# Kernel optimization log

Measured on AMD Instinct MI355X. Metric: run time of the kernel, lower is better.

The kernel has to match this reference:

```python
"""Hybrid diffusion / flow-matching backbone: 4 interleaved layers over latent tokens plus an un-noised context prefix.

Inputs:
  x      (BATCH, SEQ, D_MODEL)     noisy latent tokens on a grid of width GRID_W (row = t // GRID_W, col = t % GRID_W)
  c      (BATCH, D_MODEL)          per-sample conditioning vector (timestep embedding + pooled condition)
  ctx    (BATCH, CTX_LEN, D_MODEL) context tokens (no grid, no position)
  c_ctx  (D_MODEL,)                learned conditioning vector for context tokens
  plus all per-layer weights.
Output:
  (BATCH, SEQ, D_MODEL) latent stream after the final RMSNorm.

Layer i uses token mixer (i mod 3): 0 = short gated convolution, 1 = grouped-query attention with
qk-RMSNorm and 2-D axial rotary, 2 = multi-head latent attention with a decoupled 2-D rotary key.
Every layer is followed by a SwiGLU FFN. All sub-layers: pre-RMSNorm + adaLN shift/scale/gate.
Context and latent tokens share every layer weight; context reads only context, latents read
context + latents (one softmax over [context keys ; latent keys]).
"""
import jax, jax.numpy as jnp
from jax import lax

D_MODEL = 1024
BATCH = 8
SEQ = 2048
DEPTH = 4

GRID_W = 64
CTX_LEN = 256
N_MIXERS = 3
Q_BLOCK = 128
ROPE_THETA = 10000.0
EPS = 1e-6
N_MOD = 6
FFN_HIDDEN = -(-(8 * D_MODEL) // (3 * 256)) * 256
CONV_WIDTH = 3
GQA_HEAD_DIM = 128
GQA_HEADS = D_MODEL // GQA_HEAD_DIM
GQA_KV_HEADS = max(GQA_HEADS // 4, 1)
GQA_GROUP = GQA_HEADS // GQA_KV_HEADS
GQA_SCALE = GQA_HEAD_DIM ** -0.5
MLA_HEADS = D_MODEL // 128
MLA_NOPE = 128
MLA_ROPE = 64
MLA_V = 128
MLA_KV_RANK = D_MODEL // 4
MLA_Q_RANK = 3 * MLA_KV_RANK
MLA_SCALE = (MLA_NOPE + MLA_ROPE) ** -0.5
N_A = (DEPTH + 2) // 3
N_B = (DEPTH + 1) // 3
N_C = DEPTH // 3


def rmsnorm(x, g):
    x32 = x.astype(jnp.float32)
    y = x32 * lax.rsqrt(jnp.mean(x32 * x32, axis=-1, keepdims=True) + EPS)
    return (y * g.astype(jnp.float32)).astype(x.dtype)


def modulation(cond_act, w, b):
    m = cond_act @ w + b
    return jnp.split(m[:, None, :], N_MOD, axis=-1)


def modulate(x, g, shift, scale):
    return rmsnorm(x, g) * (1 + scale) + shift


def swiglu(h, w1, w3, w2):
    return (jax.nn.silu(h @ w1) * (h @ w3)) @ w2


def axial_angles(rows, cols, rot_dim):
    n = rot_dim // 4
    freqs = ROPE_THETA ** (-jnp.arange(n, dtype=jnp.float32) / n)
    return jnp.concatenate([rows[:, None] * freqs, cols[:, None] * freqs], axis=-1)


def apply_rope(x, ang):
    half = ang.shape[-1]
    shape = (1, ang.shape[0]) + (1,) * (x.ndim - 3) + (half,)
    cos = jnp.cos(ang).reshape(shape)
    sin = jnp.sin(ang).reshape(shape)
    x32 = x.astype(jnp.float32)
    x1, x2 = x32[..., :half], x32[..., half:]
    return jnp.concatenate([x1 * cos - x2 * sin, x1 * sin + x2 * cos], axis=-1).astype(x.dtype)


def attend(q, k, v, scale):
    s = jnp.einsum('bqkgd,btkd->bkgqt', q, k, preferred_element_type=jnp.float32) * scale
    p = jax.nn.softmax(s, axis=-1).astype(v.dtype)
    return jnp.einsum('bkgqt,btkd->bqkgd', p, v)


def blocked_attend(q, k, v, scale):
    B, S = q.shape[0], q.shape[1]
    nb = S // Q_BLOCK
    qb = jnp.moveaxis(q.reshape((B, nb, Q_BLOCK) + q.shape[2:]), 1, 0)
    out = lax.map(lambda qq: attend(qq, k, v, scale), qb)
    out = jnp.moveaxis(out, 0, 1)
    return out.reshape((B, S) + out.shape[3:])


def short_conv_mixer(h, w_in, conv_w, w_out):
    S = h.shape[1]
    b_gate, c_gate, xv = jnp.split(h @ w_in, 3, axis=-1)
    pad = CONV_WIDTH // 2
    u = jnp.pad(c_gate * xv, ((0, 0), (pad, pad), (0, 0)))
    z = u[:, 0:S] * conv_w[0]
    for k in range(1, CONV_WIDTH):
        z = z + u[:, k:k + S] * conv_w[k]
    return (b_gate * z) @ w_out


def gqa_mixer(h_ctx, h_lat, wq, wk, wv, q_norm_g, k_norm_g, wo, ang, ctx_out):
    def proj(h):
        B, S, _ = h.shape
        q = (h @ wq).reshape(B, S, GQA_KV_HEADS, GQA_GROUP, GQA_HEAD_DIM)
        k = (h @ wk).reshape(B, S, GQA_KV_HEADS, GQA_HEAD_DIM)
        v = (h @ wv).reshape(B, S, GQA_KV_HEADS, GQA_HEAD_DIM)
        return rmsnorm(q, q_norm_g), rmsnorm(k, k_norm_g), v
    q_c, k_c, v_c = proj(h_ctx)
    q_l, k_l, v_l = proj(h_lat)
    q_l = apply_rope(q_l, ang)
    k_l = apply_rope(k_l, ang)
    k_all = jnp.concatenate([k_c, k_l], axis=1)
    v_all = jnp.concatenate([v_c, v_l], axis=1)
    B, S = h_lat.shape[0], h_lat.shape[1]
    y_l = blocked_attend(q_l, k_all, v_all, GQA_SCALE).reshape(B, S, GQA_HEADS * GQA_HEAD_DIM) @ wo
    y_c = None
    if ctx_out:
        L = h_ctx.shape[1]
        y_c = attend(q_c, k_c, v_c, GQA_SCALE).reshape(B, L, GQA_HEADS * GQA_HEAD_DIM) @ wo
    return y_c, y_l


def mla_project(h, w_dq, q_norm_g, w_uq, w_dkv, kv_norm_g, w_ukv, ang):
    B, S, _ = h.shape
    cq = rmsnorm(h @ w_dq, q_norm_g)
    q = (cq @ w_uq).reshape(B, S, MLA_HEADS, MLA_NOPE + MLA_ROPE)
    q_nope, q_pe = q[..., :MLA_NOPE], q[..., MLA_NOPE:]
    ckv_pe = h @ w_dkv
    ckv = rmsnorm(ckv_pe[..., :MLA_KV_RANK], kv_norm_g)
    k_pe = ckv_pe[..., None, MLA_KV_RANK:]
    kv = (ckv @ w_ukv).reshape(B, S, MLA_HEADS, MLA_NOPE + MLA_V)
    k_nope, v = kv[..., :MLA_NOPE], kv[..., MLA_NOPE:]
    if ang is not None:
        q_pe = apply_rope(q_pe, ang)
        k_pe = apply_rope(k_pe, ang)
    q = jnp.concatenate([q_nope, q_pe], axis=-1)[:, :, :, None, :]
    k = jnp.concatenate([k_nope, jnp.broadcast_to(k_pe, (B, S, MLA_HEADS, MLA_ROPE))], axis=-1)
    return q, k, v


def mla_mixer(h_ctx, h_lat, w_dq, q_norm_g, w_uq, w_dkv, kv_norm_g, w_ukv, wo, ang, ctx_out):
    q_c, k_c, v_c = mla_project(h_ctx, w_dq, q_norm_g, w_uq, w_dkv, kv_norm_g, w_ukv, None)
    q_l, k_l, v_l = mla_project(h_lat, w_dq, q_norm_g, w_uq, w_dkv, kv_norm_g, w_ukv, ang)
    k_all = jnp.concatenate([k_c, k_l], axis=1)
    v_all = jnp.concatenate([v_c, v_l], axis=1)
    B, S = h_lat.shape[0], h_lat.shape[1]
    y_l = blocked_attend(q_l, k_all, v_all, MLA_SCALE).reshape(B, S, MLA_HEADS * MLA_V) @ wo
    y_c = None
    if ctx_out:
        L = h_ctx.shape[1]
        y_c = attend(q_c, k_c, v_c, MLA_SCALE).reshape(B, L, MLA_HEADS * MLA_V) @ wo
    return y_c, y_l


def setup_inputs(seed: int = 0) -> dict:
    key = jax.random.key(seed)
    ks = iter(jax.random.split(key, 40))
    D = D_MODEL
    f32 = jnp.float32

    def w(shape, fan_in, mult=1.0):
        return jax.random.normal(next(ks), shape, f32) * (mult * fan_in ** -0.5)

    def gain(shape):
        return 1.0 + 0.02 * jax.random.normal(next(ks), shape, f32)

    return {
        'x': jax.random.normal(next(ks), (BATCH, SEQ, D), f32),
        'c': jax.random.normal(next(ks), (BATCH, D), f32),
        'ctx': jax.random.normal(next(ks), (BATCH, CTX_LEN, D), f32),
        'c_ctx': jax.random.normal(next(ks), (D,), f32),
        'ada_w': w((DEPTH, D, N_MOD * D), D, 0.5),
        'ada_b': 0.02 * jax.random.normal(next(ks), (DEPTH, N_MOD * D), f32),
        'norm1_g': gain((DEPTH, D)),
        'norm2_g': gain((DEPTH, D)),
        'ffn_w1': w((DEPTH, D, FFN_HIDDEN), D),
        'ffn_w3': w((DEPTH, D, FFN_HIDDEN), D),
        'ffn_w2': w((DEPTH, FFN_HIDDEN, D), FFN_HIDDEN),
        'conv_w_in': w((N_A, D, 3 * D), D),
        'conv_w': w((N_A, CONV_WIDTH, D), CONV_WIDTH),
        'conv_w_out': w((N_A, D, D), D),
        'gqa_wq': w((N_B, D, GQA_HEADS * GQA_HEAD_DIM), D),
        'gqa_wk': w((N_B, D, GQA_KV_HEADS * GQA_HEAD_DIM), D),
        'gqa_wv': w((N_B, D, GQA_KV_HEADS * GQA_HEAD_DIM), D),
        'gqa_q_norm': gain((N_B, GQA_HEAD_DIM)),
        'gqa_k_norm': gain((N_B, GQA_HEAD_DIM)),
        'gqa_wo': w((N_B, GQA_HEADS * GQA_HEAD_DIM, D), GQA_HEADS * GQA_HEAD_DIM),
        'mla_w_dq': w((N_C, D, MLA_Q_RANK), D),
        'mla_q_norm': gain((N_C, MLA_Q_RANK)),
        'mla_w_uq': w((N_C, MLA_Q_RANK, MLA_HEADS * (MLA_NOPE + MLA_ROPE)), MLA_Q_RANK),
        'mla_w_dkv': w((N_C, D, MLA_KV_RANK + MLA_ROPE), D),
        'mla_kv_norm': gain((N_C, MLA_KV_RANK)),
        'mla_w_ukv': w((N_C, MLA_KV_RANK, MLA_HEADS * (MLA_NOPE + MLA_V)), MLA_KV_RANK),
        'mla_wo': w((N_C, MLA_HEADS * MLA_V, D), MLA_HEADS * MLA_V),
        'final_g': gain((D,)),
    }


def reference(x, c, ctx, c_ctx, ada_w, ada_b, norm1_g, norm2_g, ffn_w1, ffn_w3, ffn_w2,
              conv_w_in, conv_w, conv_w_out,
              gqa_wq, gqa_wk, gqa_wv, gqa_q_norm, gqa_k_norm, gqa_wo,
              mla_w_dq, mla_q_norm, mla_w_uq, mla_w_dkv, mla_kv_norm, mla_w_ukv, mla_wo,
              final_g):
    S = x.shape[1]
    ROWS = S // GRID_W
    rows = jnp.repeat(jnp.arange(ROWS, dtype=jnp.float32), GRID_W)
    cols = jnp.tile(jnp.arange(GRID_W, dtype=jnp.float32), ROWS)
    ang_gqa = axial_angles(rows, cols, GQA_HEAD_DIM)
    ang_mla = axial_angles(rows, cols, MLA_ROPE)

    cond_lat = jax.nn.silu(c)
    cond_ctx = jax.nn.silu(c_ctx)[None]

    for i in range(DEPTH):
        kind = i % N_MIXERS
        j = i // N_MIXERS
        ctx_out = i < DEPTH - 1
        sh1, sc1, g1, sh2, sc2, g2 = modulation(cond_lat, ada_w[i], ada_b[i])
        csh1, csc1, cg1, csh2, csc2, cg2 = modulation(cond_ctx, ada_w[i], ada_b[i])

        h_lat = modulate(x, norm1_g[i], sh1, sc1)
        h_ctx = modulate(ctx, norm1_g[i], csh1, csc1) if (ctx_out or kind != 0) else None

        if kind == 0:
            y_lat = short_conv_mixer(h_lat, conv_w_in[j], conv_w[j], conv_w_out[j])
            y_ctx = short_conv_mixer(h_ctx, conv_w_in[j], conv_w[j], conv_w_out[j]) if ctx_out else None
        elif kind == 1:
            y_ctx, y_lat = gqa_mixer(h_ctx, h_lat, gqa_wq[j], gqa_wk[j], gqa_wv[j],
                                     gqa_q_norm[j], gqa_k_norm[j], gqa_wo[j], ang_gqa, ctx_out)
        else:
            y_ctx, y_lat = mla_mixer(h_ctx, h_lat, mla_w_dq[j], mla_q_norm[j], mla_w_uq[j],
                                     mla_w_dkv[j], mla_kv_norm[j], mla_w_ukv[j], mla_wo[j],
                                     ang_mla, ctx_out)

        x = x + g1 * y_lat
        x = x + g2 * swiglu(modulate(x, norm2_g[i], sh2, sc2), ffn_w1[i], ffn_w3[i], ffn_w2[i])
        if ctx_out:
            ctx = ctx + cg1 * y_ctx
            ctx = ctx + cg2 * swiglu(modulate(ctx, norm2_g[i], csh2, csc2), ffn_w1[i], ffn_w3[i], ffn_w2[i])

    return rmsnorm(x, final_g)
```

## Files before the change

### kernel.hip

```cpp
#include <hip/hip_runtime.h>
#include <hip/hip_cooperative_groups.h>
#include <cstdio>
#include <cstdint>
namespace cg = cooperative_groups;

#define LAS __attribute__((address_space(3)))
typedef unsigned short bf16_t;
typedef short bf16x8 __attribute__((ext_vector_type(8)));
typedef short s16x4 __attribute__((ext_vector_type(4)));
typedef float f32x4 __attribute__((ext_vector_type(4)));
typedef float f32x16 __attribute__((ext_vector_type(16)));
typedef unsigned u32x4 __attribute__((ext_vector_type(4)));
typedef unsigned u32x2 __attribute__((ext_vector_type(2)));
#define DI __device__ __forceinline__

constexpr int NB = 8, SEQ = 2048, DM = 1024, CTXL = 256, RPB = SEQ + CTXL  , T = NB * RPB  ;
constexpr int FF = 2816, NMOD = 6 * DM;
constexpr float EPS = 1e-6f;
constexpr int NTHREADS = 512, NWAVES = 8;

constexpr size_t AL(size_t x) { return (x + 255) / 256 * 256; }
constexpr size_t WS_XC = 0;
constexpr size_t WS_MOD = WS_XC + AL((size_t)NB * CTXL * DM * 4);
constexpr size_t WS_RGC = WS_MOD + AL((size_t)4 * 9 * NMOD * 4);
// ... 498 lines not shown
  { auto rr = __builtin_amdgcn_permlane32_swap(__float_as_uint(ps), __float_as_uint(ps), false, false);
    ps = __uint_as_float(rr[0]) + __uint_as_float(rr[1]); }
  l_reg = l_reg * alpha + ps;
#define PK4(P, BASE, OUT) do { unsigned a0 = cvtpk(P[BASE + 0], P[BASE + 1]), a1 = cvtpk(P[BASE + 2], P[BASE + 3]);   \
    unsigned b0 = cvtpk(P[BASE + 4], P[BASE + 5]), b1 = cvtpk(P[BASE + 6], P[BASE + 7]);                              \
    auto r0 = __builtin_amdgcn_permlane32_swap(a0, b0, false, false); auto r1 = __builtin_amdgcn_permlane32_swap(a1, b1, false, false); \
    u32x4 w = {r0[0], r1[0], r0[1], r1[1]}; OUT = *reinterpret_cast<bf16x8*>(&w); } while (0)
  PK4(p0, 0, pa0); PK4(p0, 8, pa1); PK4(p1, 0, pa2); PK4(p1, 8, pa3);
#undef PK4
}
#define KSWZ2(row, colB, RB) ((row) * (RB) + ((colB) ^ (((row) & 7) << 4)))
template <int DQK>
DI void qkt(f32x16& p0, f32x16& p1, const char* Ks, const bf16x8* qr, const char* qx, int r32, int hi) {
  constexpr int RB = DQK * 2;
  p0 = f32x16{}; p1 = f32x16{};
#pragma unroll
  for (int d0 = 0; d0 < DQK / 16; ++d0) { int cb = (d0 * 16 + hi * 8) * 2;
    bf16x8 b0 = *reinterpret_cast<const bf16x8*>(Ks + KSWZ2(r32, cb, RB));
    bf16x8 b1 = *reinterpret_cast<const bf16x8*>(Ks + KSWZ2(32 + r32, cb, RB));
    bf16x8 qf; if (d0 < 8) qf = qr[d0 < 8 ? d0 : 0]; else qf = *reinterpret_cast<const bf16x8*>(qx + (d0 - 8) * 1024);
    p0 = __builtin_amdgcn_mfma_f32_32x32x16_bf16(b0, qf, p0, 0, 0, 0);
    p1 = __builtin_amdgcn_mfma_f32_32x32x16_bf16(b1, qf, p1, 0, 0, 0); }
}
DI int v_st(int k, int c) { const int kk = (k & ~0xC) | ((k & 4) << 1) | ((k & 8) >> 1); return ((kk >> 3) * 4 + (c >> 5)) * 512 + ((kk & 7) * 32 + (c & 31)) * 2; }
DI int v_rd_base(int lane) { return ((lane & 3) << 3) | (((lane >> 2) & 3) << 6) | (((lane >> 4) & 1) << 5) | (((lane >> 5) & 1) << 8); }
constexpr int v_rd_off(int d0, int ks, int half) { return d0 * 512 + ks * 4096 + half * 2048; }
template <int OFF> DI s16x4 tr_read(int vb) {
  s16x4 r; asm volatile("ds_read_b64_tr_b16 %0, %1 offset:%2" : "=&v"(r) : "v"(vb), "i"(OFF) : "memory"); return r;
}
template <int D0> DI void pv_one(f32x16& od, int vb, bf16x8 pa0, bf16x8 pa1, bf16x8 pa2, bf16x8 pa3) {
  const s16x4 l0 = tr_read<v_rd_off(D0, 0, 0)>(vb), h0 = tr_read<v_rd_off(D0, 0, 1)>(vb), l1 = tr_read<v_rd_off(D0, 1, 0)>(vb), h1 = tr_read<v_rd_off(D0, 1, 1)>(vb);
  const s16x4 l2 = tr_read<v_rd_off(D0, 2, 0)>(vb), h2 = tr_read<v_rd_off(D0, 2, 1)>(vb), l3 = tr_read<v_rd_off(D0, 3, 0)>(vb), h3 = tr_read<v_rd_off(D0, 3, 1)>(vb);
  asm volatile("s_waitcnt lgkmcnt(0)" ::: "memory"); SBAR();
#define PK(L, H) (bf16x8){L[0], L[1], L[2], L[3], H[0], H[1], H[2], H[3]}
  od = __builtin_amdgcn_mfma_f32_32x32x16_bf16(pa0, PK(l0, h0), od, 0, 0, 0);
  od = __builtin_amdgcn_mfma_f32_32x32x16_bf16(pa1, PK(l1, h1), od, 0, 0, 0);
  od = __builtin_amdgcn_mfma_f32_32x32x16_bf16(pa2, PK(l2, h2), od, 0, 0, 0);
  od = __builtin_amdgcn_mfma_f32_32x32x16_bf16(pa3, PK(l3, h3), od, 0, 0, 0);
#undef PK
}
DI void pv_d0(f32x16* o, int vb, bf16x8 pa0, bf16x8 pa1, bf16x8 pa2, bf16x8 pa3) {
  pv_one<0>(o[0], vb, pa0, pa1, pa2, pa3); pv_one<1>(o[1], vb, pa0, pa1, pa2, pa3); pv_one<2>(o[2], vb, pa0, pa1, pa2, pa3); pv_one<3>(o[3], vb, pa0, pa1, pa2, pa3);
}

template <int DQK, int LDQ, int LDK, int SDEPTH>
DI void attn_body(const bf16_t* Qb, const bf16_t* Kh, const bf16_t* Vh, const bf16_t* Ph, bf16_t* Ob, int seq, char* lds) {
  constexpr int ND = DQK / 16, KRB = DQK * 2, SHM_K = KVBLK * KRB, LDO = 1024;
  const int tid = otid(), wid = tid >> 6, lane = tid & 63, r32 = lane & 31, hi = lane >> 5;
  char* V_lds = lds; char* K_lds = lds + 2 * SHM_V;
  float* ws = (float*)(lds + 2 * SHM_V + 2 * SHM_K) + wid * 64; float* li_l = ws; float* al_l = ws + 32;
  float m_reg = -1e30f, l_reg = 0; f32x16 o[4] = {}; bf16x8 qr[8];
  const bf16_t* Qw = Qb + (long)(wid * QBLK + r32) * LDQ + hi * 8;
#pragma unroll
  for (int d0 = 0; d0 < 8; ++d0) qr[d0] = __builtin_nontemporal_load(reinterpret_cast<const bf16x8*>(Qw + d0 * 16));
  char* qx = lds + 2 * SHM_V + 2 * SHM_K + NW * 256 + wid * 4096 + lane * 16;
  if constexpr (DQK == 192) {
#pragma unroll
    for (int d0 = 8; d0 < ND; ++d0) *reinterpret_cast<bf16x8*>(qx + (d0 - 8) * 1024) = ld8(Qw + d0 * 16);
    asm volatile("s_waitcnt lgkmcnt(0)" ::: "memory");
  }
  const int sr = tid >> 4, sc = (tid & 15) * 8, vst0 = v_st(sr, sc), vst1 = v_st(32 + sr, sc);
  const int pr = tid >> 3, pc = (tid & 7) * 8;
  const int vb0 = (int)(uintptr_t)V_lds + v_rd_base(lane);
  struct { bf16x8 vs0, vs1, ks0, ks1, ps; } sr_[SDEPTH];
#define SLOAD(i, k0) do { sr_[i].vs0 = ld8(&Vh[(long)((k0) + sr) * LDK + sc]); sr_[i].vs1 = ld8(&Vh[(long)((k0) + 32 + sr) * LDK + sc]); \
    sr_[i].ks0 = ld8(&Kh[(long)((k0) + sr) * LDK + sc]); sr_[i].ks1 = ld8(&Kh[(long)((k0) + 32 + sr) * LDK + sc]);                       \
    if constexpr (DQK == 192) sr_[i].ps = ld8(&Ph[(long)((k0) + pr) * 64 + pc]); } while (0)
#define SWRITE(b, i) do { *(bf16x8*)(V_lds + (b) * SHM_V + vst0) = sr_[i].vs0;          \
    *(bf16x8*)(V_lds + (b) * SHM_V + vst1) = sr_[i].vs1; int kc = sc * 2;               \
    *(bf16x8*)(K_lds + (b) * SHM_K + KSWZ2(sr, kc, KRB)) = sr_[i].ks0;                  \
    *(bf16x8*)(K_lds + (b) * SHM_K + KSWZ2(32 + sr, kc, KRB)) = sr_[i].ks1;             \
    if constexpr (DQK == 192) *(bf16x8*)(K_lds + (b) * SHM_K + KSWZ2(pr, 256 + pc * 2, KRB)) = sr_[i].ps; } while (0)
#define SWAIT() do { if constexpr (SDEPTH == 2) { if constexpr (DQK == 192) asm volatile("s_waitcnt vmcnt(5)" ::: "memory"); else asm volatile("s_waitcnt vmcnt(4)" ::: "memory"); } \
    else asm volatile("s_waitcnt vmcnt(0)" ::: "memory"); } while (0)
#define RESC(a) do { if (__any((a) < 1.f)) { if (hi == 0) al_l[r32] = (a); asm volatile("s_waitcnt lgkmcnt(0)" ::: "memory"); \
    _Pragma("unroll") for (int d = 0; d < 4; ++d) _Pragma("unroll") for (int r = 0; r < 16; ++r) o[d][r] *= al_l[crow(r, hi)]; } } while (0)
  f32x16 pA0, pA1, pB0, pB1; float mnA, mnB, alA, alB; bf16x8 pa0, pa1, pa2, pa3; const int NT = seq / KVBLK;
  constexpr int SE = 0, SO = SDEPTH - 1;
  SLOAD(SE, 0); asm volatile("s_waitcnt vmcnt(0)" ::: "memory"); SWRITE(0, SE); __syncthreads();
  qkt<DQK>(pA0, pA1, K_lds, qr, qx, r32, hi); partialSM<DQK>(pA0, pA1, m_reg, mnA, alA);
  SLOAD(SO, KVBLK); if constexpr (SDEPTH == 2) { if (2 < NT) SLOAD(SE, 2 * KVBLK); }
  SWAIT(); SWRITE(1, SO); __syncthreads();
  for (int j = 1; j + 1 < NT; j += 2) {
    SBAR(); qkt<DQK>(pB0, pB1, K_lds + SHM_K, qr, qx, r32, hi);
    finishSM(pA0, pA1, alA, l_reg, pa0, pa1, pa2, pa3); SBAR();
    SLOAD(SO, (j + SDEPTH) * KVBLK); SBAR();
    pv_d0(o, vb0, pa0, pa1, pa2, pa3); partialSM<DQK>(pB0, pB1, m_reg, mnB, alB);
    __syncthreads(); SWAIT(); SWRITE(0, SE);
    RESC(alB); __syncthreads();
    SBAR(); qkt<DQK>(pA0, pA1, K_lds, qr, qx, r32, hi);
    finishSM(pB0, pB1, alB, l_reg, pa0, pa1, pa2, pa3); SBAR();
    if (SDEPTH == 1 || j + 3 < NT) SLOAD(SE, (j + 1 + SDEPTH) * KVBLK); SBAR();
    pv_d0(o, vb0 + (int)SHM_V, pa0, pa1, pa2, pa3); partialSM<DQK>(pA0, pA1, m_reg, mnA, alA);
    __syncthreads(); SWAIT(); SWRITE(1, SO);
    RESC(alA); __syncthreads();
  }
  SBAR(); qkt<DQK>(pB0, pB1, K_lds + SHM_K, qr, qx, r32, hi);
  finishSM(pA0, pA1, alA, l_reg, pa0, pa1, pa2, pa3); SBAR();
  pv_d0(o, vb0, pa0, pa1, pa2, pa3); partialSM<DQK>(pB0, pB1, m_reg, mnB, alB);
  __syncthreads(); RESC(alB);
  finishSM(pB0, pB1, alB, l_reg, pa0, pa1, pa2, pa3); SBAR();
  pv_d0(o, vb0 + (int)SHM_V, pa0, pa1, pa2, pa3);
  if (hi == 0) li_l[r32] = l_reg; asm volatile("s_waitcnt lgkmcnt(0)" ::: "memory");
  float rli[16];
#pragma unroll
  for (int r = 0; r < 16; ++r) rli[r] = __builtin_amdgcn_rcpf(li_l[crow(r, hi)]);
  bf16_t* Ow = Ob + (long)(wid * QBLK) * LDO;
// ... 173 lines not shown
DI void shw_phase(unsigned char* ws, LAS unsigned char* lds, int first, int stride, int set, int lo, int hi) {
    const int tid = otid(), lane = tid & 63, w = tid >> 6;
    const float* MOD = (const float*)(ws + WS_MOD);
    LAS float* shl = (LAS float*)lds; LAS float* red = shl + 9 * DM;
    int cur = -1;
    for (int it = lo + first; it < hi; it += stride) {
        const bf16_t* Wt; const float* sh; float* out; int N, c, cid;
        if (!set) {
            if (it < 48) { cid = 0; c = it; Wt = (const bf16_t*)(ws + WS_WCI); sh = MOD; out = (float*)(ws + WS_SHWI); N = 3072; }
            else { cid = 4; c = it - 48; Wt = (const bf16_t*)(ws + WS_WUP); sh = MOD + 3 * DM; out = (float*)(ws + WS_SHWU); N = 5632; }
        } else {
            if (it < 24) { cid = 1; c = it; Wt = (const bf16_t*)(ws + WS_WQKV); sh = MOD + (size_t)1 * 9 * NMOD; out = (float*)(ws + WS_SHWI) + 1 * 9 * 3072; N = 1536; }
            else if (it < 44) { cid = 2; c = it - 24; Wt = (const bf16_t*)(ws + WS_WD); sh = MOD + (size_t)2 * 9 * NMOD; out = (float*)(ws + WS_SHWI) + 2 * 9 * 3072; N = 1280; }
            else if (it < 92) { cid = 3; c = it - 44; Wt = (const bf16_t*)(ws + WS_WCI + SZ_WCI); sh = MOD + (size_t)3 * 9 * NMOD; out = (float*)(ws + WS_SHWI) + 3 * 9 * 3072; N = 3072; }
            else { const int q = it - 92, l = 1 + q / 88; cid = 4 + l; c = q - (l - 1) * 88; Wt = (const bf16_t*)(ws + WS_WUP + l * SZ_WUP); sh = MOD + (size_t)l * 9 * NMOD + 3 * DM; out = (float*)(ws + WS_SHWU) + (size_t)l * 9 * 5632; N = 5632; }
        }
        if (cid != cur) { __syncthreads(); for (int i = tid; i < 9 * DM; i += NTHREADS) shl[i] = sh[(size_t)(i >> 10) * NMOD + (i & 1023)]; cur = cid; __syncthreads(); }
        const u32x4* wp = (const u32x4*)(Wt + (size_t)(c * 64 + lane) * DM + 128 * w);
        float a[9];
#pragma unroll
        for (int mi = 0; mi < 9; ++mi) a[mi] = 0.f;
#pragma unroll 4
        for (int ch = 0; ch < 16; ++ch) { const u32x4 wv = wp[ch];
            const float e0 = bflo(wv.x), e1 = bfhi(wv.x), e2 = bflo(wv.y), e3 = bfhi(wv.y), e4 = bflo(wv.z), e5 = bfhi(wv.z), e6 = bflo(wv.w), e7 = bfhi(wv.w);
#pragma unroll
            for (int mi = 0; mi < 9; ++mi) { const LAS f32x4* sp = (const LAS f32x4*)(shl + mi * DM + 128 * w + 8 * ch); const f32x4 s0 = sp[0], s1 = sp[1];
                a[mi] += (s0.x * e0 + s0.y * e1) + (s0.z * e2 + s0.w * e3) + (s1.x * e4 + s1.y * e5) + (s1.z * e6 + s1.w * e7); } }
#pragma unroll
        for (int mi = 0; mi < 9; ++mi) red[(w * 9 + mi) * 64 + lane] = a[mi];
        __syncthreads();
        for (int o = tid; o < 9 * 64; o += NTHREADS) { const int mi = o >> 6, c2 = o & 63; float sum = 0.f;
#pragma unroll
            for (int q = 0; q < 8; ++q) sum += red[(q * 9 + mi) * 64 + c2];
            out[(size_t)mi * N + c * 64 + c2] = sum; }
        __syncthreads();
    }
}

DI void conv_phase(const bf16_t* __restrict__ BUF1, const float* __restrict__ cw, bf16_t* __restrict__ H, bool latonly, int G) {
    const int gt = blockIdx.x * NTHREADS + otid(), NT_ = G * NTHREADS;
    if ((NT_ & 127) == 0) {
        const int c8 = (gt & 127) * 8, rstep = NT_ >> 7;
        float w0[8], w1[8], w2[8];
#pragma unroll
        for (int q = 0; q < 8; ++q) { w0[q] = cw[c8 + q]; w1[q] = cw[DM + c8 + q]; w2[q] = cw[2 * DM + c8 + q]; }
#pragma unroll 3
        for (int r = gt >> 7; r < T; r += rstep) {
            const int b = r / RPB, w = r - b * RPB;
            if (latonly && w < CTXL) continue;
            const bool hp = !(w == 0 || w == CTXL), hn = !(w == CTXL - 1 || w == RPB - 1);
            const bf16_t* up = BUF1 + (size_t)r * 2048 + 1024 + c8;
            const u32x4 zero = {0u, 0u, 0u, 0u};
            const u32x4 uc = *(const u32x4*)up, um = hp ? *(const u32x4*)(up - 2048) : zero, un = hn ? *(const u32x4*)(up + 2048) : zero;
            const u32x4 bb = __builtin_nontemporal_load((const u32x4*)(BUF1 + (size_t)r * 2048 + c8));
            u32x4 o;
#pragma unroll
            for (int q = 0; q < 4; ++q) {
                const float z0 = bflo(um[q]) * w0[2 * q] + bflo(uc[q]) * w1[2 * q] + bflo(un[q]) * w2[2 * q];
                const float z1 = bfhi(um[q]) * w0[2 * q + 1] + bfhi(uc[q]) * w1[2 * q + 1] + bfhi(un[q]) * w2[2 * q + 1];
                o[q] = pk2(bflo(bb[q]) * z0, bfhi(bb[q]) * z1);
            }
            *(u32x4*)(H + (size_t)r * DM + c8) = o;
        }
        return;
    }
    for (int idx = gt; idx < T * 128; idx += NT_) {
        const int r = idx >> 7, c8 = (idx & 127) * 8; const int b = r / RPB, w = r - b * RPB;
        if (latonly && w < CTXL) continue;
        const bool hp = !(w == 0 || w == CTXL), hn = !(w == CTXL - 1 || w == RPB - 1);
        const bf16_t* up = BUF1 + (size_t)r * 2048 + 1024 + c8;
        const u32x4 zero = {0u, 0u, 0u, 0u};
        const u32x4 uc = *(const u32x4*)up, um = hp ? *(const u32x4*)(up - 2048) : zero, un = hn ? *(const u32x4*)(up + 2048) : zero;
        const u32x4 bb = *(const u32x4*)(BUF1 + (size_t)r * 2048 + c8);
        u32x4 o;
#pragma unroll
        for (int q = 0; q < 4; ++q) {
            const int ch = c8 + 2 * q;
            const float z0 = bflo(um[q]) * cw[ch] + bflo(uc[q]) * cw[DM + ch] + bflo(un[q]) * cw[2 * DM + ch];
            const float z1 = bfhi(um[q]) * cw[ch + 1] + bfhi(uc[q]) * cw[DM + ch + 1] + bfhi(un[q]) * cw[2 * DM + ch + 1];
            o[q] = pk2(bflo(bb[q]) * z0, bfhi(bb[q]) * z1);
        }
        *(u32x4*)(H + (size_t)r * DM + c8) = o;
    }
}

DI void gqa_qknorm_phase(bf16_t* QKV, const float* qg, const float* kg, const float* cosT, const float* sinT, int G) {
    const int tid = otid(), lane = tid & 63, gw = blockIdx.x * NWAVES + (tid >> 6), NGW = G * NWAVES;
    for (int r = gw; r < T; r += NGW) {
        const int b = r / RPB, w = r - b * RPB; const bool lat = w >= CTXL; const int pos = w - CTXL;
        const float c = lat ? cosT[pos * 64 + lane] : 1.f, s = lat ? sinT[pos * 64 + lane] : 0.f;
        bf16_t* p = QKV + (size_t)r * 1536;
        float x1[10], x2[10], sq[10];
#pragma unroll
        for (int hh = 0; hh < 10; ++hh) { x1[hh] = bf2f(p[hh * 128 + lane]); x2[hh] = bf2f(p[hh * 128 + 64 + lane]); }
#pragma unroll
        for (int hh = 0; hh < 10; ++hh) sq[hh] = x1[hh] * x1[hh] + x2[hh] * x2[hh];
#pragma unroll
        for (int o = 1; o < 64; o <<= 1)
#pragma unroll
            for (int hh = 0; hh < 10; ++hh) sq[hh] += __shfl_xor(sq[hh], o);
        const float qg1 = qg[lane], qg2 = qg[64 + lane], kg1 = kg[lane], kg2 = kg[64 + lane];
#pragma unroll
        for (int hh = 0; hh < 10; ++hh) {
            const float rstd = 1.0f / sqrtf(sq[hh] * (1.f / 128.f) + EPS);
            const float y1 = x1[hh] * rstd * (hh < 8 ? qg1 : kg1), y2 = x2[hh] * rstd * (hh < 8 ? qg2 : kg2);
            p[hh * 128 + lane] = (bf16_t)f2bf(y1 * c - y2 * s); p[hh * 128 + 64 + lane] = (bf16_t)f2bf(y1 * s + y2 * c);
        }
    }
}

DI void mla_norm_phase(const float* C1, const float* qg, const float* kvg, const float* cosT, const float* sinT, bf16_t* CQ, bf16_t* CKV, bf16_t* KPE, int G) {
    const int tid = otid(), lane = tid & 63, gw = blockIdx.x * NWAVES + (tid >> 6), NGW = G * NWAVES;
    for (int r = gw; r < T; r += NGW) {
        const int b = r / RPB, w = r - b * RPB; const bool lat = w >= CTXL; const int pos = w - CTXL;
        const float* cr = C1 + (size_t)r * 1280;
        f32x4 v[3]; float ss = 0.f;
#pragma unroll
        for (int j = 0; j < 3; ++j) { v[j] = ((const f32x4*)cr)[lane + 64 * j]; ss += (v[j].x * v[j].x + v[j].y * v[j].y) + (v[j].z * v[j].z + v[j].w * v[j].w); }
        const float rq = 1.0f / sqrtf(wave_sum(ss) * (1.f / 768.f) + EPS);
#pragma unroll
        for (int j = 0; j < 3; ++j) { const int col = 4 * (lane + 64 * j); const f32x4 gv = *(const f32x4*)(qg + col); const f32x4 o = v[j] * rq * gv;
            u32x2 w2; w2.x = pk2(o.x, o.y); w2.y = pk2(o.z, o.w); *(u32x2*)(CQ + (size_t)r * 768 + col) = w2; }
        const f32x4 kv = ((const f32x4*)(cr + 768))[lane];
        const float rk = 1.0f / sqrtf(wave_sum((kv.x * kv.x + kv.y * kv.y) + (kv.z * kv.z + kv.w * kv.w)) * (1.f / 256.f) + EPS);
        { const f32x4 gv = *(const f32x4*)(kvg + 4 * lane); const f32x4 o = kv * rk * gv;
          u32x2 w2; w2.x = pk2(o.x, o.y); w2.y = pk2(o.z, o.w); *(u32x2*)(CKV + (size_t)r * 256 + 4 * lane) = w2; }
        if (lane < 32) { const float x1 = cr[1024 + lane], x2 = cr[1056 + lane];
            const float c = lat ? cosT[pos * 32 + lane] : 1.f, s = lat ? sinT[pos * 32 + lane] : 0.f;
            KPE[(size_t)r * 64 + lane] = (bf16_t)f2bf(x1 * c - x2 * s); KPE[(size_t)r * 64 + 32 + lane] = (bf16_t)f2bf(x1 * s + x2 * c); }
    }
}

template <int DQK, int LDQ, int LDK, int SDEPTH>
DI void attn_phase(const bf16_t* Q, int qhs, const bf16_t* Kb, const bf16_t* Vb, int khs, int kdiv, const bf16_t* KPE, bf16_t* O, char* lds, int G, int nunits) {
    for (int u = blockIdx.x; u < nunits; u += G) {
        int b, h, qrow, nk;
        if (u < 512) { h = u & 7; const int qb = (u >> 3) & 7; b = u >> 6; qrow = b * RPB + CTXL + qb * 256; nk = RPB; }
        else { const int uc = u - 512; h = uc & 7; b = uc >> 3; qrow = b * RPB; nk = CTXL; }
        const int kvh = h / kdiv; const size_t krow = (size_t)b * RPB;
        att::attn_body<DQK, LDQ, LDK, SDEPTH>(Q + (size_t)qrow * LDQ + h * qhs, Kb + krow * LDK + kvh * khs, Vb + krow * LDK + kvh * khs, KPE + krow * 64,
                                               O + (size_t)qrow * DM + h * 128, nk, lds);
        __syncthreads();
    }
}

#define XB_TMO      128
#define XB_XCNT(j)  (256  + 64 * (j))
#define XB_XSUB(j)  (1280 + 64 * (j))
#define XB_XGEN(j)  (2304 + 64 * (j))
#define XB_TOP      3328
#define XB_TOPGEN   3392
#define XCD_BAR_WORDS 3456
#define XB_SPIN_CAP (1u << 20)
DI unsigned xb_ld(unsigned* p)              { return __hip_atomic_load(p, __ATOMIC_RELAXED, __HIP_MEMORY_SCOPE_AGENT); }
DI unsigned xb_add(unsigned* p, unsigned v) { return __hip_atomic_fetch_add(p, v, __ATOMIC_RELAXED, __HIP_MEMORY_SCOPE_AGENT); }
DI unsigned xb_xcc_id() { return (unsigned)__builtin_amdgcn_s_getreg((3 << 11) | 20) & 0xFu; }
#define XB_SPIN(cond, bar) do { unsigned _sp = 0; while (cond) { __builtin_amdgcn_s_sleep(1); \
    if ((++_sp & 255u) == 0u) { if (xb_ld(&(bar)[XB_TMO])) break; if (_sp > XB_SPIN_CAP) { atomicAdd(&(bar)[XB_TMO], 1u); break; } } } } while (0)
struct XcdBarrier { unsigned* bar; unsigned x; volatile LAS unsigned* st; };
DI XcdBarrier xcd_barrier_post(unsigned* bar, volatile LAS unsigned* st) {
    XcdBarrier b; b.bar = bar; b.x = 0u; b.st = st;
    if (threadIdx.x == 0) { const unsigned x = xb_xcc_id(); st[2] = x; (void)xb_add(&bar[XB_XCNT(x)], 1u); }
    return b;
}
DI void xcd_barrier_complete(unsigned* bar, unsigned x, unsigned& nloc, unsigned& nx) {
    const unsigned G = gridDim.x * gridDim.y * gridDim.z;
    unsigned sum, cnt, mine, sp = 0u;
    for (;;) {
        sum = 0u; cnt = 0u; mine = 0u;
#pragma unroll
        for (unsigned j = 0; j < 16; ++j) { const unsigned c = xb_ld(&bar[XB_XCNT(j)]); sum += c; cnt += (c > 0u) ? 1u : 0u; mine = (j == x) ? c : mine; }
        if (sum == G) break;
        __builtin_amdgcn_s_sleep(1);
        if ((++sp & 255u) == 0u) { if (xb_ld(&bar[XB_TMO])) break; if (sp > XB_SPIN_CAP) { atomicAdd(&bar[XB_TMO], 1u); break; } }
    }
    nloc = mine > 0u ? mine : 1u; nx = cnt > 0u ? cnt : 1u;
}
DI void xcd_barrier(const XcdBarrier& b) {
    asm volatile("s_waitcnt vmcnt(0)" ::: "memory");
    __syncthreads();
    if (threadIdx.x == 0) {
        unsigned* bar = b.bar; asm volatile("" : "+s"(bar));
        __builtin_amdgcn_s_waitcnt(0);
        unsigned nloc = b.st[0], nx = b.st[1]; const unsigned bx = b.st[2];
        if (nloc == 0u) { xcd_barrier_complete(bar, bx, nloc, nx); b.st[0] = nloc; b.st[1] = nx; }
        const unsigned old = xb_add(&bar[XB_XSUB(bx)], 1u);
        const unsigned gen = old / nloc;
        if (old + 1u == (gen + 1u) * nloc) {
            __builtin_amdgcn_fence(__ATOMIC_RELEASE, "agent");
            asm volatile("s_waitcnt vmcnt(0)" ::: "memory");
            const unsigned og = xb_add(&bar[XB_TOP], 1u);
            const unsigned tg = og / nx;
            if (og + 1u == (tg + 1u) * nx) xb_add(&bar[XB_TOPGEN], 1u);
            else XB_SPIN(xb_ld(&bar[XB_TOPGEN]) == tg, bar);
            __builtin_amdgcn_fence(__ATOMIC_ACQUIRE, "agent");
            xb_add(&bar[XB_XGEN(bx)], 1u);
            asm volatile("s_waitcnt vmcnt(0)" ::: "memory");
        } else {
            XB_SPIN(xb_ld(&bar[XB_XGEN(bx)]) == gen, bar);
            __builtin_amdgcn_fence(__ATOMIC_ACQUIRE, "agent");
            asm volatile("s_waitcnt vmcnt(0)" ::: "memory");
        }
    }
    __syncthreads();
}

__global__ void __launch_bounds__(NTHREADS, 2) fwd_megakernel(Params P) {
    extern __shared__ __attribute__((aligned(16))) unsigned char lds_raw[];
    cg::grid_group grid = cg::this_grid();
    LAS unsigned char* lds = (LAS unsigned char*)lds_raw;
    const int G = gridDim.x;
    unsigned char* ws = P.ws;
    volatile LAS unsigned* MISC = (volatile LAS unsigned*)(lds + 131072);
    if (threadIdx.x < 16) MISC[threadIdx.x] = 0u;
    __syncthreads();
    const XcdBarrier xbar = xcd_barrier_post((unsigned*)(ws + WS_CTL), MISC + 8);
#define GRID_SYNC() xcd_barrier(xbar)
    float* XL = P.out; float* XC = (float*)(ws + WS_XC);
    const float* MOD = (const float*)(ws + WS_MOD);
    bf16_t* H = (bf16_t*)(ws + WS_H); bf16_t* BUF1 = (bf16_t*)(ws + WS_BUF1); bf16_t* ACT = (bf16_t*)(ws + WS_ACT);

    bf16_t* XS = (bf16_t*)(ws + WS_XS); float* SS = (float*)(ws + WS_SS);
    prologue_phase(P, lds, G);
    if (G > 65535) grid.sync();
    GRID_SYNC();
    prenorm_phase(P.in[0], P.in[2], P.in[6], MOD + 1 * DM, XS, SS, G);
    shw_phase(ws, lds, blockIdx.x, G, 0, 0, 136); shw_phase(ws, lds, blockIdx.x, G, 1, 0, 356);
    GRID_SYNC();

    for (int L = 0; L < 4; ++L) {
        const int kind = L % 3, j = L / 3; const bool latonly = (L == 3);
        const bool latout = (L >= 2);
        const float* srcL = (L == 0) ? P.in[0] : XL; const float* srcC = (L == 0) ? P.in[2] : XC;
        const float* modL = MOD + (size_t)L * 9 * NMOD;
        const float* ssA = SS + (size_t)(2 * L) * T; const float* ssB = SS + (size_t)(2 * L + 1) * T;
        const float* shwI = (const float*)(ws + WS_SHWI) + (size_t)L * 9 * 3072; const float* shwU = (const float*)(ws + WS_SHWU) + (size_t)L * 9 * 5632;
        const bf16_t* Wout;
        if (kind == 0) {
            { pg8::Gemm g{XS, (const bf16_t*)(ws + WS_WCI + j * SZ_WCI), DM, DM}; pg8::Sched S; S.init(latonly, 3072, G, blockIdx.x);
              pg8::Epi<pg8::EK_CONVIN> E{}; E.O = BUF1; E.ldc = 2048; E.ss = ssA; E.shw = shwI; E.shwN = 3072;
              pg8::gemm_phase(lds, g, S, E); }
            GRID_SYNC();
            conv_phase(BUF1, P.in[12] + (size_t)j * 3 * DM, H, latonly, G);
            GRID_SYNC();
            Wout = (const bf16_t*)(ws + WS_WCO + j * SZ_WSQ);
        } else if (kind == 1) {
            { pg8::Gemm g{XS, (const bf16_t*)(ws + WS_WQKV), DM, DM}; pg8::Sched S; S.init(0, 1536, G, blockIdx.x);
              pg8::Epi<pg8::EK_QKV> E{}; E.O = BUF1; E.ldc = 1536; E.ss = ssA; E.shw = shwI; E.shwN = 1536; E.g1 = P.in[17]; E.g2 = P.in[18];
              E.cosT = (const float*)(ws + WS_RGC); E.sinT = (const float*)(ws + WS_RGS); E.xlds = lds + 131072 + 4096;
              pg8::gemm_phase(lds, g, S, E); }
            GRID_SYNC();
            attn_phase<128, 1536, 1536, 2>(BUF1, 128, BUF1 + 1024, BUF1 + 1280, 128, 4, BUF1, H, (char*)lds_raw, G, 576);
            GRID_SYNC();
            Wout = (const bf16_t*)(ws + WS_WGO);
        } else {
            bf16_t* QM = (bf16_t*)(ws + WS_ACT);
            bf16_t* CQ = QM + (size_t)T * 1536; bf16_t* CKV = CQ + (size_t)T * 768; bf16_t* KPE = (bf16_t*)(ws + WS_KPE);
            float* SSQ = SS + (size_t)8 * T; float* SSKV = SS + (size_t)9 * T;
            { pg8::Gemm g{XS, (const bf16_t*)(ws + WS_WD), DM, DM}; pg8::Sched S; S.init(0, 1280, G, blockIdx.x);
              pg8::Epi<pg8::EK_MLAD> E{}; E.O = CQ; E.O2 = CKV; E.O3 = KPE; E.g1 = P.in[21]; E.g2 = P.in[24]; E.ssa = SSQ; E.ssb = SSKV;
              E.cosT = (const float*)(ws + WS_RMC); E.sinT = (const float*)(ws + WS_RMS); E.ss = ssA; E.shw = shwI; E.shwN = 1280;
              pg8::gemm_phase(lds, g, S, E); }
            GRID_SYNC();
            { pg8::Gemm g{CQ, (const bf16_t*)(ws + WS_WUQ), 768, 768}; pg8::Sched S; S.init(1, 1536, G, blockIdx.x, 768);
              pg8::Epi<pg8::EK_MLAQ> E{}; E.O = QM; E.ldc = 1536; E.cosT = (const float*)(ws + WS_RMC); E.sinT = (const float*)(ws + WS_RMS); E.ss = SSQ; E.inv_n = 1.f / 768.f;
              pg8::gemm_phase(lds, g, S, E); }
            { pg8::Gemm g{CKV, (const bf16_t*)(ws + WS_WUKV), 256, 256}; pg8::Sched S; S.init(0, 2048, G, blockIdx.x, 256, 1);
              pg8::Epi<pg8::EK_BF16> E{}; E.O = BUF1; E.ldc = 2048; E.ss = SSKV; E.inv_n = 1.f / 256.f;
              pg8::gemm_phase(lds, g, S, E); }
            GRID_SYNC();
            attn_phase<192, 1536, 2048, 1>(QM, 192, BUF1, BUF1 + 128, 256, 1, KPE, H, (char*)lds_raw, G, 512);
            GRID_SYNC();
            Wout = (const bf16_t*)(ws + WS_WMO);
        }
        const bool splitk = !latout && G == 256;
        { pg8::Gemm g{H, Wout, DM, DM};
          pg8::Epi<pg8::EK_RESID> E{}; E.srcL = srcL; E.srcC = srcC; E.dstL = XL; E.dstC = XC; E.gate = modL + 2 * DM; E.slab = (float*)BUF1;
          E.gnext = P.in[7] + L * DM; E.scnext = modL + 4 * DM; E.ssnext = SS + (size_t)(2 * L + 1) * T; E.XS = XS;
          pg8::Sched S; S.init(latout, DM, G, blockIdx.x, DM, 0, splitk); pg8::gemm_phase(lds, g, S, E); }
        GRID_SYNC();
        if (splitk) {
            ctxfix_phase(srcC, XC, (const float*)BUF1, modL + 2 * DM, P.in[7] + L * DM, modL + 4 * DM, XS, SS + (size_t)(2 * L + 1) * T, G);
            GRID_SYNC();
        }
        { pg8::Gemm g{XS, (const bf16_t*)(ws + WS_WUP + L * SZ_WUP), DM, DM}; pg8::Sched S; S.init(latout, 2 * FF, G, blockIdx.x);
          pg8::Epi<pg8::EK_SWIGLU> E{}; E.O = ACT; E.ldc = FF; E.ss = ssB; E.shw = shwU; E.shwN = 5632;
          pg8::gemm_phase(lds, g, S, E); }
        GRID_SYNC();
        { pg8::Gemm g{ACT, (const bf16_t*)(ws + WS_WDN + L * SZ_WDN), FF, FF};
          pg8::Epi<pg8::EK_RESID> E{}; E.srcL = XL; E.srcC = XC; E.dstL = XL; E.dstC = XC; E.gate = modL + 5 * DM; E.slab = (float*)BUF1;
          if (L < 3) { E.gnext = P.in[6] + (L + 1) * DM; E.scnext = MOD + (size_t)(L + 1) * 9 * NMOD + 1 * DM; E.ssnext = SS + (size_t)(2 * L + 2) * T; E.XS = XS; }
          pg8::Sched S; S.init(latout, DM, G, blockIdx.x, FF, 0, splitk); pg8::gemm_phase(lds, g, S, E); }
        GRID_SYNC();
        if (splitk) {
            ctxfix_phase(XC, XC, (const float*)BUF1, modL + 5 * DM, P.in[6] + (L + 1) * DM, MOD + (size_t)(L + 1) * 9 * NMOD + 1 * DM, XS, SS + (size_t)(2 * L + 2) * T, G);
            GRID_SYNC();
        }
    }
    const int ftid = otid(), lane = ftid & 63, gw = blockIdx.x * NWAVES + (ftid >> 6), NGW = G * NWAVES;
    for (int r = gw; r < NB * SEQ; r += 2 * NGW) {
        const int r2 = r + NGW; const bool has2 = r2 < NB * SEQ;
        float* xr = XL + (size_t)r * DM; float* xr2 = XL + (size_t)(has2 ? r2 : r) * DM; f32x4 v[4], v2[4]; float ss = 0.f, ss2 = 0.f;
#pragma unroll
        for (int q = 0; q < 4; ++q) { v[q] = __builtin_nontemporal_load((const f32x4*)xr + lane + 64 * q); v2[q] = __builtin_nontemporal_load((const f32x4*)xr2 + lane + 64 * q); }
#pragma unroll
        for (int q = 0; q < 4; ++q) { ss += (v[q].x * v[q].x + v[q].y * v[q].y) + (v[q].z * v[q].z + v[q].w * v[q].w); ss2 += (v2[q].x * v2[q].x + v2[q].y * v2[q].y) + (v2[q].z * v2[q].z + v2[q].w * v2[q].w); }
#pragma unroll
        for (int o = 1; o < 64; o <<= 1) { ss += __shfl_xor(ss, o); ss2 += __shfl_xor(ss2, o); }
        const float rstd = 1.0f / sqrtf(ss * (1.f / DM) + EPS), rstd2 = 1.0f / sqrtf(ss2 * (1.f / DM) + EPS);
#pragma unroll
        for (int q = 0; q < 4; ++q) { const f32x4 gv = ((const f32x4*)P.in[27])[lane + 64 * q]; __builtin_nontemporal_store(v[q] * rstd * gv, (f32x4*)xr + lane + 64 * q); if (has2) __builtin_nontemporal_store(v2[q] * rstd2 * gv, (f32x4*)xr2 + lane + 64 * q); }
    }
}

extern "C" void kernel_launch(void* const* d_in, const int* in_sizes, int n_in, void* d_out, int out_size, void* d_ws, size_t ws_size, hipStream_t stream) {
    static int grid = 0;
    if (grid == 0) {
        if (n_in != 28 || in_sizes[0] != NB * SEQ * DM || out_size != NB * SEQ * DM || ws_size < WS_END) {
            fprintf(stderr, "kernel_launch: shape/workspace mismatch: n_in %d in0 %d out %d ws %zu (need %zu)\n", n_in, n_in > 0 ? in_sizes[0] : -1, out_size, ws_size, (size_t)WS_END); grid = -1; return; }
        int dev = 0, cus = 0, per_cu = 0;
        if (hipGetDevice(&dev) != hipSuccess || hipDeviceGetAttribute(&cus, hipDeviceAttributeMultiprocessorCount, dev) != hipSuccess) { grid = -1; return; }
        if (hipFuncSetAttribute((const void*)fwd_megakernel, hipFuncAttributeMaxDynamicSharedMemorySize, LDS_BYTES) != hipSuccess) { fprintf(stderr, "kernel_launch: hipFuncSetAttribute failed\n"); grid = -1; return; }
        if (hipOccupancyMaxActiveBlocksPerMultiprocessor(&per_cu, (const void*)fwd_megakernel, NTHREADS, LDS_BYTES) != hipSuccess || per_cu < 1) { fprintf(stderr, "kernel_launch: occupancy query says %d\n", per_cu); per_cu = 1; }
        (void)hipGetLastError();
        grid = cus;
    }
    if (grid < 0) return;
    Params p{};
    for (int i = 0; i < 28; ++i) p.in[i] = (const float*)d_in[i];
    p.out = (float*)d_out; p.ws = (unsigned char*)d_ws;
    if (hipMemsetAsync((char*)d_ws + WS_CTL, 0, CTL_BYTES, stream) != hipSuccess) { fprintf(stderr, "kernel_launch: memset failed\n"); return; }
    void* args[] = {&p};
    hipError_t e = hipLaunchCooperativeKernel((const void*)fwd_megakernel, dim3(grid), dim3(NTHREADS), args, LDS_BYTES, stream);
    if (e != hipSuccess) fprintf(stderr, "kernel_launch: cooperative launch failed: %s (grid %d)\n", hipGetErrorString(e), grid);
}
```

Baseline: 2.586 ms.

## Remap block work index by XCD-contiguous virtual rank; drop nontemporal hints

Computes a virtual block rank from per-XCD arrival counts recorded at the barrier, so that blocks on the same XCD get contiguous work indices in every GEMM and attention schedule. The aim is better L2 locality per XCD, since neighbouring tiles share operands. It also replaces several nontemporal loads and stores with ordinary ones so that reused data can stay in cache. The rank computation depends on barrier arrival counts, which adds some complexity and risks an uneven or duplicated mapping if the counts are off.

```diff
diff --git a/kernel.hip b/kernel.hip
--- a/kernel.hip
+++ b/kernel.hip
@@ -574,7 +574,7 @@
   float m_reg = -1e30f, l_reg = 0; f32x16 o[4] = {}; bf16x8 qr[8];
   const bf16_t* Qw = Qb + (long)(wid * QBLK + r32) * LDQ + hi * 8;
 #pragma unroll
-  for (int d0 = 0; d0 < 8; ++d0) qr[d0] = __builtin_nontemporal_load(reinterpret_cast<const bf16x8*>(Qw + d0 * 16));
+  for (int d0 = 0; d0 < 8; ++d0) qr[d0] = ld8(Qw + d0 * 16);
   char* qx = lds + 2 * SHM_V + 2 * SHM_K + NW * 256 + wid * 4096 + lane * 16;
   if constexpr (DQK == 192) {
 #pragma unroll
@@ -854,7 +854,7 @@
             const bf16_t* up = BUF1 + (size_t)r * 2048 + 1024 + c8;
             const u32x4 zero = {0u, 0u, 0u, 0u};
             const u32x4 uc = *(const u32x4*)up, um = hp ? *(const u32x4*)(up - 2048) : zero, un = hn ? *(const u32x4*)(up + 2048) : zero;
-            const u32x4 bb = __builtin_nontemporal_load((const u32x4*)(BUF1 + (size_t)r * 2048 + c8));
+            const u32x4 bb = *(const u32x4*)(BUF1 + (size_t)r * 2048 + c8);
             u32x4 o;
 #pragma unroll
             for (int q = 0; q < 4; ++q) {
@@ -934,8 +934,8 @@
 }
 
 template <int DQK, int LDQ, int LDK, int SDEPTH>
-DI void attn_phase(const bf16_t* Q, int qhs, const bf16_t* Kb, const bf16_t* Vb, int khs, int kdiv, const bf16_t* KPE, bf16_t* O, char* lds, int G, int nunits) {
-    for (int u = blockIdx.x; u < nunits; u += G) {
+DI void attn_phase(const bf16_t* Q, int qhs, const bf16_t* Kb, const bf16_t* Vb, int khs, int kdiv, const bf16_t* KPE, bf16_t* O, char* lds, int G, int nunits, int vc) {
+    for (int u = vc; u < nunits; u += G) {
         int b, h, qrow, nk;
         if (u < 512) { h = u & 7; const int qb = (u >> 3) & 7; b = u >> 6; qrow = b * RPB + CTXL + qb * 256; nk = RPB; }
         else { const int uc = u - 512; h = uc & 7; b = uc >> 3; qrow = b * RPB; nk = CTXL; }
@@ -962,7 +962,7 @@
 struct XcdBarrier { unsigned* bar; unsigned x; volatile LAS unsigned* st; };
 DI XcdBarrier xcd_barrier_post(unsigned* bar, volatile LAS unsigned* st) {
     XcdBarrier b; b.bar = bar; b.x = 0u; b.st = st;
-    if (threadIdx.x == 0) { const unsigned x = xb_xcc_id(); st[2] = x; (void)xb_add(&bar[XB_XCNT(x)], 1u); }
+    if (threadIdx.x == 0) { const unsigned x = xb_xcc_id(); st[2] = x; st[3] = xb_add(&bar[XB_XCNT(x)], 1u); }
     return b;
 }
 DI void xcd_barrier_complete(unsigned* bar, unsigned x, unsigned& nloc, unsigned& nx) {
@@ -1026,6 +1026,13 @@
     prologue_phase(P, lds, G);
     if (G > 65535) grid.sync();
     GRID_SYNC();
+    if (threadIdx.x == 0) {
+        unsigned* barw = (unsigned*)(ws + WS_CTL); const unsigned myx = MISC[10], rank = MISC[11]; unsigned v = 0u;
+        for (unsigned jx = 0; jx < 16; ++jx) { const unsigned c = xb_ld(&barw[XB_XCNT(jx)]); v += (c < rank ? c : rank) + ((jx < myx && c > rank) ? 1u : 0u); }
+        MISC[12] = v;
+    }
+    __syncthreads();
+    const int vc = __builtin_amdgcn_readfirstlane((int)MISC[12]);
     prenorm_phase(P.in[0], P.in[2], P.in[6], MOD + 1 * DM, XS, SS, G);
     shw_phase(ws, lds, blockIdx.x, G, 0, 0, 136); shw_phase(ws, lds, blockIdx.x, G, 1, 0, 356);
     GRID_SYNC();
@@ -1039,7 +1046,7 @@
         const float* shwI = (const float*)(ws + WS_SHWI) + (size_t)L * 9 * 3072; const float* shwU = (const float*)(ws + WS_SHWU) + (size_t)L * 9 * 5632;
         const bf16_t* Wout;
         if (kind == 0) {
-            { pg8::Gemm g{XS, (const bf16_t*)(ws + WS_WCI + j * SZ_WCI), DM, DM}; pg8::Sched S; S.init(latonly, 3072, G, blockIdx.x);
+            { pg8::Gemm g{XS, (const bf16_t*)(ws + WS_WCI + j * SZ_WCI), DM, DM}; pg8::Sched S; S.init(latonly, 3072, G, vc);
               pg8::Epi<pg8::EK_CONVIN> E{}; E.O = BUF1; E.ldc = 2048; E.ss = ssA; E.shw = shwI; E.shwN = 3072;
               pg8::gemm_phase(lds, g, S, E); }
             GRID_SYNC();
@@ -1047,31 +1054,31 @@
             GRID_SYNC();
             Wout = (const bf16_t*)(ws + WS_WCO + j * SZ_WSQ);
         } else if (kind == 1) {
-            { pg8::Gemm g{XS, (const bf16_t*)(ws + WS_WQKV), DM, DM}; pg8::Sched S; S.init(0, 1536, G, blockIdx.x);
+            { pg8::Gemm g{XS, (const bf16_t*)(ws + WS_WQKV), DM, DM}; pg8::Sched S; S.init(0, 1536, G, vc);
               pg8::Epi<pg8::EK_QKV> E{}; E.O = BUF1; E.ldc = 1536; E.ss = ssA; E.shw = shwI; E.shwN = 1536; E.g1 = P.in[17]; E.g2 = P.in[18];
               E.cosT = (const float*)(ws + WS_RGC); E.sinT = (const float*)(ws + WS_RGS); E.xlds = lds + 131072 + 4096;
               pg8::gemm_phase(lds, g, S, E); }
             GRID_SYNC();
-            attn_phase<128, 1536, 1536, 2>(BUF1, 128, BUF1 + 1024, BUF1 + 1280, 128, 4, BUF1, H, (char*)lds_raw, G, 576);
+            attn_phase<128, 1536, 1536, 2>(BUF1, 128, BUF1 + 1024, BUF1 + 1280, 128, 4, BUF1, H, (char*)lds_raw, G, 576, vc);
             GRID_SYNC();
             Wout = (const bf16_t*)(ws + WS_WGO);
         } else {
             bf16_t* QM = (bf16_t*)(ws + WS_ACT);
             bf16_t* CQ = QM + (size_t)T * 1536; bf16_t* CKV = CQ + (size_t)T * 768; bf16_t* KPE = (bf16_t*)(ws + WS_KPE);
             float* SSQ = SS + (size_t)8 * T; float* SSKV = SS + (size_t)9 * T;
-            { pg8::Gemm g{XS, (const bf16_t*)(ws + WS_WD), DM, DM}; pg8::Sched S; S.init(0, 1280, G, blockIdx.x);
+            { pg8::Gemm g{XS, (const bf16_t*)(ws + WS_WD), DM, DM}; pg8::Sched S; S.init(0, 1280, G, vc);
               pg8::Epi<pg8::EK_MLAD> E{}; E.O = CQ; E.O2 = CKV; E.O3 = KPE; E.g1 = P.in[21]; E.g2 = P.in[24]; E.ssa = SSQ; E.ssb = SSKV;
               E.cosT = (const float*)(ws + WS_RMC); E.sinT = (const float*)(ws + WS_RMS); E.ss = ssA; E.shw = shwI; E.shwN = 1280;
               pg8::gemm_phase(lds, g, S, E); }
             GRID_SYNC();
-            { pg8::Gemm g{CQ, (const bf16_t*)(ws + WS_WUQ), 768, 768}; pg8::Sched S; S.init(1, 1536, G, blockIdx.x, 768);
+            { pg8::Gemm g{CQ, (const bf16_t*)(ws + WS_WUQ), 768, 768}; pg8::Sched S; S.init(1, 1536, G, vc, 768);
               pg8::Epi<pg8::EK_MLAQ> E{}; E.O = QM; E.ldc = 1536; E.cosT = (const float*)(ws + WS_RMC); E.sinT = (const float*)(ws + WS_RMS); E.ss = SSQ; E.inv_n = 1.f / 768.f;
               pg8::gemm_phase(lds, g, S, E); }
-            { pg8::Gemm g{CKV, (const bf16_t*)(ws + WS_WUKV), 256, 256}; pg8::Sched S; S.init(0, 2048, G, blockIdx.x, 256, 1);
+            { pg8::Gemm g{CKV, (const bf16_t*)(ws + WS_WUKV), 256, 256}; pg8::Sched S; S.init(0, 2048, G, vc, 256, 1);
               pg8::Epi<pg8::EK_BF16> E{}; E.O = BUF1; E.ldc = 2048; E.ss = SSKV; E.inv_n = 1.f / 256.f;
               pg8::gemm_phase(lds, g, S, E); }
             GRID_SYNC();
-            attn_phase<192, 1536, 2048, 1>(QM, 192, BUF1, BUF1 + 128, 256, 1, KPE, H, (char*)lds_raw, G, 512);
+            attn_phase<192, 1536, 2048, 1>(QM, 192, BUF1, BUF1 + 128, 256, 1, KPE, H, (char*)lds_raw, G, 512, vc);
             GRID_SYNC();
             Wout = (const bf16_t*)(ws + WS_WMO);
         }
@@ -1079,20 +1086,20 @@
         { pg8::Gemm g{H, Wout, DM, DM};
           pg8::Epi<pg8::EK_RESID> E{}; E.srcL = srcL; E.srcC = srcC; E.dstL = XL; E.dstC = XC; E.gate = modL + 2 * DM; E.slab = (float*)BUF1;
           E.gnext = P.in[7] + L * DM; E.scnext = modL + 4 * DM; E.ssnext = SS + (size_t)(2 * L + 1) * T; E.XS = XS;
-          pg8::Sched S; S.init(latout, DM, G, blockIdx.x, DM, 0, splitk); pg8::gemm_phase(lds, g, S, E); }
+          pg8::Sched S; S.init(latout, DM, G, vc, DM, 0, splitk); pg8::gemm_phase(lds, g, S, E); }
         GRID_SYNC();
         if (splitk) {
             ctxfix_phase(srcC, XC, (const float*)BUF1, modL + 2 * DM, P.in[7] + L * DM, modL + 4 * DM, XS, SS + (size_t)(2 * L + 1) * T, G);
             GRID_SYNC();
         }
-        { pg8::Gemm g{XS, (const bf16_t*)(ws + WS_WUP + L * SZ_WUP), DM, DM}; pg8::Sched S; S.init(latout, 2 * FF, G, blockIdx.x);
+        { pg8::Gemm g{XS, (const bf16_t*)(ws + WS_WUP + L * SZ_WUP), DM, DM}; pg8::Sched S; S.init(latout, 2 * FF, G, vc);
           pg8::Epi<pg8::EK_SWIGLU> E{}; E.O = ACT; E.ldc = FF; E.ss = ssB; E.shw = shwU; E.shwN = 5632;
           pg8::gemm_phase(lds, g, S, E); }
         GRID_SYNC();
         { pg8::Gemm g{ACT, (const bf16_t*)(ws + WS_WDN + L * SZ_WDN), FF, FF};
           pg8::Epi<pg8::EK_RESID> E{}; E.srcL = XL; E.srcC = XC; E.dstL = XL; E.dstC = XC; E.gate = modL + 5 * DM; E.slab = (float*)BUF1;
           if (L < 3) { E.gnext = P.in[6] + (L + 1) * DM; E.scnext = MOD + (size_t)(L + 1) * 9 * NMOD + 1 * DM; E.ssnext = SS + (size_t)(2 * L + 2) * T; E.XS = XS; }
-          pg8::Sched S; S.init(latout, DM, G, blockIdx.x, FF, 0, splitk); pg8::gemm_phase(lds, g, S, E); }
+          pg8::Sched S; S.init(latout, DM, G, vc, FF, 0, splitk); pg8::gemm_phase(lds, g, S, E); }
         GRID_SYNC();
         if (splitk) {
             ctxfix_phase(XC, XC, (const float*)BUF1, modL + 5 * DM, P.in[6] + (L + 1) * DM, MOD + (size_t)(L + 1) * 9 * NMOD + 1 * DM, XS, SS + (size_t)(2 * L + 2) * T, G);
@@ -1104,14 +1111,14 @@
         const int r2 = r + NGW; const bool has2 = r2 < NB * SEQ;
         float* xr = XL + (size_t)r * DM; float* xr2 = XL + (size_t)(has2 ? r2 : r) * DM; f32x4 v[4], v2[4]; float ss = 0.f, ss2 = 0.f;
 #pragma unroll
-        for (int q = 0; q < 4; ++q) { v[q] = __builtin_nontemporal_load((const f32x4*)xr + lane + 64 * q); v2[q] = __builtin_nontemporal_load((const f32x4*)xr2 + lane + 64 * q); }
+        for (int q = 0; q < 4; ++q) { v[q] = ((const f32x4*)xr)[lane + 64 * q]; v2[q] = ((const f32x4*)xr2)[lane + 64 * q]; }
 #pragma unroll
         for (int q = 0; q < 4; ++q) { ss += (v[q].x * v[q].x + v[q].y * v[q].y) + (v[q].z * v[q].z + v[q].w * v[q].w); ss2 += (v2[q].x * v2[q].x + v2[q].y * v2[q].y) + (v2[q].z * v2[q].z + v2[q].w * v2[q].w); }
 #pragma unroll
         for (int o = 1; o < 64; o <<= 1) { ss += __shfl_xor(ss, o); ss2 += __shfl_xor(ss2, o); }
         const float rstd = 1.0f / sqrtf(ss * (1.f / DM) + EPS), rstd2 = 1.0f / sqrtf(ss2 * (1.f / DM) + EPS);
 #pragma unroll
-        for (int q = 0; q < 4; ++q) { const f32x4 gv = ((const f32x4*)P.in[27])[lane + 64 * q]; __builtin_nontemporal_store(v[q] * rstd * gv, (f32x4*)xr + lane + 64 * q); if (has2) __builtin_nontemporal_store(v2[q] * rstd2 * gv, (f32x4*)xr2 + lane + 64 * q); }
+        for (int q = 0; q < 4; ++q) { const f32x4 gv = ((const f32x4*)P.in[27])[lane + 64 * q]; ((f32x4*)xr)[lane + 64 * q] = v[q] * rstd * gv; if (has2) ((f32x4*)xr2)[lane + 64 * q] = v2[q] * rstd2 * gv; }
     }
 }
 
```

Measured after the change: 2.576 ms. No clear change (-0.4%).
